# Kernel tuning notes

Hardware: AMD Instinct MI355X
Metric: run time of the kernel (lower is better)

Reference implementation:

```python
"""Two-layer hybrid bidirectional encoder trunk.

Layer 0 (even): one combined input projection feeds three parallel head groups
  A: global grouped-query attention, per-head RMS-normalised q/k, 2-D axial rotary
     positions (row = t // GRID_W on the first half of each head, column = t % GRID_W
     on the second half), swept in 128-query blocks;
  B: +-128-token windowed grouped-query attention with a learned per-head sink logit
     and a shared T5 relative-position bias (32 log-spaced buckets), banded blocks;
  M: 4-head cross-attention into the memory tokens,
  plus a SiLU gate path; gate * concat(A, B, M) -> one output projection.
Layer 1 (odd): one combined input projection feeds
  C: 2-D neighbourhood attention (min(8, ROWS) x 16 clamped window on the token grid,
     key rows gathered per query grid row, learned per-head 2-D offset bias);
  M: 4-head memory cross-attention,
  plus a SiLU gate path; gate * concat(C, M) -> one output projection.
Pre-RMSNorm, plain residual adds, final RMSNorm.

Inputs: x (BATCH, SEQ, D_MODEL), mem (BATCH, 256, D_MODEL), parameters.
Output: (BATCH, SEQ, D_MODEL).
"""
import math
import jax, jax.numpy as jnp
from jax import lax
import numpy as np

D_MODEL = 1024
BATCH = 8
SEQ = 4096
DEPTH = 2

GRID_W = 64
HEAD_DIM = 64
BLOCK = 128
A_HEADS = 8
A_KV = 2
B_HEADS = 8
B_KV = 2
WINDOW = 128
C_HEADS = 16
NA_ROWS = 8
NA_COLS = 16
MEM_LEN = 256
M_HEADS = 4
M_HEAD_DIM = 128
MEM_W = M_HEADS * M_HEAD_DIM
REL_BUCKETS = 32
REL_MAX_DIST = 128
ROPE_THETA = 10000.0
EPS = 1e-6
MIX_EVEN = A_HEADS * HEAD_DIM + B_HEADS * HEAD_DIM + MEM_W
MIX_ODD = C_HEADS * HEAD_DIM + MEM_W
SPLIT_EVEN = [A_HEADS * HEAD_DIM, A_KV * HEAD_DIM, A_KV * HEAD_DIM,
              B_HEADS * HEAD_DIM, B_KV * HEAD_DIM, B_KV * HEAD_DIM,
              MEM_W, MIX_EVEN]
SPLIT_ODD = [C_HEADS * HEAD_DIM, C_HEADS * HEAD_DIM, C_HEADS * HEAD_DIM,
             MEM_W, MIX_ODD]
IN_EVEN = sum(SPLIT_EVEN)
IN_ODD = sum(SPLIT_ODD)
N_EVEN = (DEPTH + 1) // 2
N_ODD = DEPTH // 2


def rmsnorm(x, g):
    xf = x.astype(jnp.float32)
    y = xf * lax.rsqrt(jnp.mean(xf * xf, axis=-1, keepdims=True) + EPS)
    return (y * g.astype(jnp.float32)).astype(x.dtype)


def split_cols(z, sizes):
    offs = [int(v) for v in np.cumsum(sizes)[:-1]]
    return jnp.split(z, offs, axis=-1)


def _rotate_axis(xa, ang):
    x1, x2 = jnp.split(xa, 2, axis=-1)
    c = jnp.cos(ang)[None, :, None, :]
    s = jnp.sin(ang)[None, :, None, :]
    return jnp.concatenate([x1 * c - x2 * s, x1 * s + x2 * c], axis=-1)


def rope_2d(x, row, col):
    half = x.shape[-1] // 2
    nf = half // 2
    freqs = jnp.power(ROPE_THETA, -jnp.arange(nf, dtype=jnp.float32) / nf)
    xf = x.astype(jnp.float32)
    ang_r = row.astype(jnp.float32)[:, None] * freqs
    ang_c = col.astype(jnp.float32)[:, None] * freqs
    out = jnp.concatenate([_rotate_axis(xf[..., :half], ang_r),
                           _rotate_axis(xf[..., half:], ang_c)], axis=-1)
    return out.astype(x.dtype)


def t5_bucket(rel):
    nb = REL_BUCKETS // 2
    max_exact = nb // 2
    ret = jnp.where(rel > 0, nb, 0)
    n = jnp.abs(rel)
    nf = jnp.maximum(n, 1).astype(jnp.float32)
    large = max_exact + (jnp.log(nf / max_exact) / math.log(REL_MAX_DIST / max_exact)
                         * (nb - max_exact)).astype(jnp.int32)
    large = jnp.minimum(large, nb - 1)
    return ret + jnp.where(n < max_exact, n, large)


def global_gqa(q, k, v):
    B, S, Hq, dh = q.shape
    Hkv = k.shape[2]
    G = Hq // Hkv
    nb = S // BLOCK
    scale = dh ** -0.5
    qb = q.reshape(B, nb, BLOCK, Hkv, G, dh).transpose(1, 0, 2, 3, 4, 5)

    def one(qblk):
        s = jnp.einsum('bqkgd,bskd->bkgqs', qblk, k).astype(jnp.float32) * scale
        p = jax.nn.softmax(s, axis=-1).astype(v.dtype)
        return jnp.einsum('bkgqs,bskd->bqkgd', p, v)

    o = lax.map(one, qb)
    return o.transpose(1, 0, 2, 3, 4, 5).reshape(B, S, Hq * dh)


def window_gqa(q, k, v, sink, rel_bias):
    B, S, Hq, dh = q.shape
    Hkv = k.shape[2]
    G = Hq // Hkv
    nb = S // BLOCK
    span = BLOCK + 2 * WINDOW
    scale = dh ** -0.5
    kp = jnp.pad(k, ((0, 0), (WINDOW, WINDOW), (0, 0), (0, 0)))
    vp = jnp.pad(v, ((0, 0), (WINDOW, WINDOW), (0, 0), (0, 0)))
    qpos = jnp.arange(BLOCK)
    kpos = jnp.arange(span) - WINDOW
    rel = kpos[None, :] - qpos[:, None]
    band = jnp.abs(rel) <= WINDOW
    bias = rel_bias.astype(jnp.float32)[t5_bucket(rel)]
    bias = bias.transpose(2, 0, 1).reshape(Hkv, G, BLOCK, span)
    sk = sink.astype(jnp.float32).reshape(Hkv, G)[None, :, :, None, None]
    qb = q.reshape(B, nb, BLOCK, Hkv, G, dh).transpose(1, 0, 2, 3, 4, 5)

    def one(args):
        i, qblk = args
        start = i * BLOCK
        kb = lax.dynamic_slice_in_dim(kp, start, span, axis=1)
        vb = lax.dynamic_slice_in_dim(vp, start, span, axis=1)
        apos = start + kpos
        valid = band & (apos >= 0)[None, :] & (apos < S)[None, :]
        s = jnp.einsum('bqkgd,bskd->bkgqs', qblk, kb).astype(jnp.float32) * scale + bias
        s = jnp.where(valid, s, -jnp.inf)
        m = jnp.maximum(jnp.max(s, axis=-1, keepdims=True), sk)
        p = jnp.exp(s - m)
        denom = jnp.sum(p, axis=-1, keepdims=True) + jnp.exp(sk - m)
        return jnp.einsum('bkgqs,bskd->bqkgd', (p / denom).astype(v.dtype), vb)

    o = lax.map(one, (jnp.arange(nb), qb))
    return o.transpose(1, 0, 2, 3, 4, 5).reshape(B, S, Hq * dh)


def neighborhood_attn(q, k, v, rpb):
    B, S, H, dh = q.shape
    rows = S // GRID_W
    kr = min(NA_ROWS, rows)
    scale = dh ** -0.5
    qg = q.reshape(B, rows, GRID_W, H, dh)
    kg = k.reshape(B, rows, GRID_W, H, dh)
    vg = v.reshape(B, rows, GRID_W, H, dh)
    col = jnp.arange(GRID_W)
    cs = jnp.clip(col - NA_COLS // 2, 0, GRID_W - NA_COLS)
    colmask = (col[None, :] >= cs[:, None]) & (col[None, :] < cs[:, None] + NA_COLS)
    dc = jnp.clip(col[None, :] - col[:, None] + NA_COLS - 1, 0, 2 * NA_COLS - 2)
    rpb_cols = rpb.astype(jnp.float32)[:, :, dc]

    def one(r):
        rs = jnp.clip(r - kr // 2, 0, rows - kr)
        kblk = lax.dynamic_slice_in_dim(kg, rs, kr, axis=1)
        vblk = lax.dynamic_slice_in_dim(vg, rs, kr, axis=1)
        qblk = lax.dynamic_index_in_dim(qg, r, axis=1, keepdims=False)
        dr = rs + jnp.arange(kr) - r + NA_ROWS - 1
        bias = jnp.take(rpb_cols, dr, axis=1).transpose(0, 2, 1, 3)
        s = jnp.einsum('bqhd,bikhd->bhqik', qblk, kblk).astype(jnp.float32) * scale + bias
        s = jnp.where(colmask[:, None, :], s, -jnp.inf)
        p = jax.nn.softmax(s.reshape(B, H, GRID_W, kr * GRID_W), axis=-1)
        p = p.reshape(B, H, GRID_W, kr, GRID_W).astype(v.dtype)
        return jnp.einsum('bhqik,bikhd->bqhd', p, vblk)

    o = lax.map(one, jnp.arange(rows))
    return o.transpose(1, 0, 2, 3, 4).reshape(B, S, H * dh)


def memory_attn(q, mk, mv):
    B, S, Hm, dm = q.shape
    s = jnp.einsum('bshd,bmhd->bhsm', q, mk).astype(jnp.float32) * (dm ** -0.5)
    p = jax.nn.softmax(s, axis=-1).astype(mv.dtype)
    return jnp.einsum('bhsm,bmhd->bshd', p, mv).reshape(B, S, Hm * dm)


def setup_inputs(seed: int = 0) -> dict:
    key = jax.random.key(seed)
    ks = jax.random.split(key, 16)
    f32 = jnp.float32
    nrm = lambda k, shp: jax.random.normal(k, shp, dtype=f32)
    return {
        "x": nrm(ks[0], (BATCH, SEQ, D_MODEL)),
        "mem": nrm(ks[1], (BATCH, MEM_LEN, D_MODEL)),
        "norm_gain": 1.0 + 0.05 * nrm(ks[2], (DEPTH, D_MODEL)),
        "mem_norm_gain": 1.0 + 0.05 * nrm(ks[3], (D_MODEL,)),
        "w_in_even": nrm(ks[4], (N_EVEN, D_MODEL, IN_EVEN)) * D_MODEL ** -0.5,
        "w_out_even": nrm(ks[5], (N_EVEN, MIX_EVEN, D_MODEL)) * MIX_EVEN ** -0.5,
        "q_norm_a": 1.0 + 0.05 * nrm(ks[6], (N_EVEN, HEAD_DIM)),
        "k_norm_a": 1.0 + 0.05 * nrm(ks[7], (N_EVEN, HEAD_DIM)),
        "sink_b": 0.5 * nrm(ks[8], (N_EVEN, B_HEADS)),
        "rel_bias": 0.5 * nrm(ks[9], (REL_BUCKETS, B_HEADS)),
        "w_in_odd": nrm(ks[10], (N_ODD, D_MODEL, IN_ODD)) * D_MODEL ** -0.5,
        "w_out_odd": nrm(ks[11], (N_ODD, MIX_ODD, D_MODEL)) * MIX_ODD ** -0.5,
        "rpb_c": 0.5 * nrm(ks[12], (N_ODD, C_HEADS, 2 * NA_ROWS - 1, 2 * NA_COLS - 1)),
        "w_mem_kv": nrm(ks[13], (DEPTH, D_MODEL, 2 * MEM_W)) * D_MODEL ** -0.5,
        "final_norm_gain": 1.0 + 0.05 * nrm(ks[14], (D_MODEL,)),
    }


def reference(x, mem, norm_gain, mem_norm_gain, w_in_even, w_out_even, q_norm_a, k_norm_a,
              sink_b, rel_bias, w_in_odd, w_out_odd, rpb_c, w_mem_kv, final_norm_gain):
    B, S, _ = x.shape
    t = jnp.arange(S)
    grid_row = t // GRID_W
    grid_col = t % GRID_W
    memn = rmsnorm(mem, mem_norm_gain)
    Mlen = mem.shape[1]
    for l in range(DEPTH):
        h = rmsnorm(x, norm_gain[l])
        mk, mv = jnp.split(memn @ w_mem_kv[l], 2, axis=-1)
        mk = mk.reshape(B, Mlen, M_HEADS, M_HEAD_DIM)
        mv = mv.reshape(B, Mlen, M_HEADS, M_HEAD_DIM)
        if l % 2 == 0:
            e = l // 2
            qa, ka, va, qb, kb, vb, qm, gate = split_cols(h @ w_in_even[e], SPLIT_EVEN)
            qa = rope_2d(rmsnorm(qa.reshape(B, S, A_HEADS, HEAD_DIM), q_norm_a[e]), grid_row, grid_col)
            ka = rope_2d(rmsnorm(ka.reshape(B, S, A_KV, HEAD_DIM), k_norm_a[e]), grid_row, grid_col)
            ya = global_gqa(qa, ka, va.reshape(B, S, A_KV, HEAD_DIM))
            yb = window_gqa(qb.reshape(B, S, B_HEADS, HEAD_DIM),
                            kb.reshape(B, S, B_KV, HEAD_DIM),
                            vb.reshape(B, S, B_KV, HEAD_DIM), sink_b[e], rel_bias)
            ym = memory_attn(qm.reshape(B, S, M_HEADS, M_HEAD_DIM), mk, mv)
            y = jnp.concatenate([ya, yb, ym], axis=-1) * jax.nn.silu(gate)
            x = x + y @ w_out_even[e]
        else:
            o = l // 2
            qc, kc, vc, qm, gate = split_cols(h @ w_in_odd[o], SPLIT_ODD)
            yc = neighborhood_attn(qc.reshape(B, S, C_HEADS, HEAD_DIM),
                                   kc.reshape(B, S, C_HEADS, HEAD_DIM),
                                   vc.reshape(B, S, C_HEADS, HEAD_DIM), rpb_c[o])
            ym = memory_attn(qm.reshape(B, S, M_HEADS, M_HEAD_DIM), mk, mv)
            y = jnp.concatenate([yc, ym], axis=-1) * jax.nn.silu(gate)
            x = x + y @ w_out_odd[o]
    return rmsnorm(x, final_norm_gain)
```

## Files before the change

### kernel.hip

```cpp
#include <hip/hip_runtime.h>
#include <hip/hip_bf16.h>
#include <cstdio>
#include <cstdint>
#include <cmath>

#define LAS __attribute__((address_space(3)))
#define DEV __device__ __forceinline__
typedef unsigned short bf16_t;
typedef short bf16x8 __attribute__((ext_vector_type(8)));
typedef short s16x4 __attribute__((ext_vector_type(4)));
typedef float f32x4 __attribute__((ext_vector_type(4)));
typedef float f32x16 __attribute__((ext_vector_type(16)));
typedef unsigned u32x4 __attribute__((ext_vector_type(4)));
typedef unsigned u32x2 __attribute__((ext_vector_type(2)));

constexpr int NB = 8, SEQ = 4096, DM = 1024, MTOK = NB * SEQ, MEML = 256;
constexpr int IN0 = 3584, IN1 = 5120, MIX = 1536;
constexpr float EPSN = 1e-6f;
constexpr float LOG2E = 1.4426950408889634f;
constexpr float C2_64 = 0.125f * LOG2E;
constexpr float C2_128 = 0.08838834764831845f * LOG2E;
constexpr int Z0_QA = 0, Z0_KA = 512, Z0_VA = 640, Z0_QB = 768, Z0_KB = 1280, Z0_VB = 1408, Z0_QM = 1536, Z0_G = 2048;
constexpr int Z1_QC = 0, Z1_KC = 1024, Z1_VC = 2048, Z1_QM = 3072, Z1_G = 3584;

// ... 534 lines not shown
    if(GK){DMA_K((t)+3,sl_cur);} if(GV){DMA_V((t)+1,sl_next);} \
    CMASK(C0,C1,t); \
    { float a=MX3(C0[0],C0[1],C1[0]),b=MX3(C0[2],C0[3],C1[1]); a=MX3(a,C1[2],C1[3]); \
      _Pragma("unroll") for(int r=4;r<16;r+=4){a=MX3(a,C0[r],C0[r+1]);b=MX3(b,C0[r+2],C0[r+3]);a=MX3(a,C1[r],C1[r+1]);b=MX3(b,C1[r+2],C1[r+3]);} \
      float rm=__builtin_fmaxf(a,b); { auto rr=__builtin_amdgcn_permlane32_swap(__float_as_uint(rm),__float_as_uint(rm),false,false); rm=__builtin_fmaxf(__uint_as_float(rr[0]),__uint_as_float(rr[1])); } \
      resc=false; \
      if(__builtin_expect(__any(rm>(float)THRL),0)){ const float dl=__builtin_fmaxf(rm,0.f); mhat+=dl; \
        _Pragma("unroll") for(int r=0;r<16;++r){C0[r]-=dl;C1[r]-=dl;} \
        _Pragma("unroll") for(int r=0;r<16;++r)negm[r]=-mhat; asm volatile("":"+v"(negm)); \
        const float f=__builtin_amdgcn_exp2f(-dl); l_reg*=f; if(hi==0)wsf[r32]=f; resc=true; } } \
    SBAR(); \
    GAPB(o[0]=__builtin_amdgcn_mfma_f32_32x32x16_bf16(PAF(0),VFR(0),o[0],0,0,0), C0,0); \
    GAPB(o[1]=__builtin_amdgcn_mfma_f32_32x32x16_bf16(PAF(0),VFR(4),o[1],0,0,0), C0,4); \
    KRD(GL,0); GAPB(o[0]=__builtin_amdgcn_mfma_f32_32x32x16_bf16(PAF(1),VFR(1),o[0],0,0,0), C0,8); \
    KRD(GL,1); GAPB(o[1]=__builtin_amdgcn_mfma_f32_32x32x16_bf16(PAF(1),VFR(5),o[1],0,0,0), C0,12); \
    KRD(GL,2); GAPB(o[0]=__builtin_amdgcn_mfma_f32_32x32x16_bf16(PAF(2),VFR(2),o[0],0,0,0), C1,0); \
    KRD(GL,3); GAPB(o[1]=__builtin_amdgcn_mfma_f32_32x32x16_bf16(PAF(2),VFR(6),o[1],0,0,0), C1,4); \
    GAPB(o[0]=__builtin_amdgcn_mfma_f32_32x32x16_bf16(PAF(3),VFR(3),o[0],0,0,0), C1,8); \
    GAPB(o[1]=__builtin_amdgcn_mfma_f32_32x32x16_bf16(PAF(3),VFR(7),o[1],0,0,0), C1,12); \
    }while(0)
  int t=1;
  #undef CMASK
  #define CMASK(P0,P1,t) do{}while(0)
  for(;t+5<NT;t+=2){
    STEP(pB0,pB1,pA0,pA1,t,true,true,true);     WAIT_BAR(2); RESC(); ROT();
    STEP(pA0,pA1,pB0,pB1,t+1,true,true,true);   WAIT_BAR(2); RESC(); ROT();
  }
  #undef CMASK
  #define CMASK(P0,P1,t) do{}while(0)
  #define ENDW(tt) do{ if((tt)+3<NT){WAIT_BAR(2);} else if((tt)+2<NT){WAIT_BAR(1);} else {WAIT_BAR(0);} }while(0)
  for(;t+1<NT;t+=2){
    STEP(pB0,pB1,pA0,pA1,t,(t+3<NT),(t+1<NT),(t+1<NT));       ENDW(t);   RESC(); ROT();
    STEP(pA0,pA1,pB0,pB1,t+1,(t+4<NT),(t+2<NT),(t+2<NT));     ENDW(t+1); RESC(); ROT();
  }
  STEP(pB0,pB1,pA0,pA1,NT-1,false,false,false); RESC();
  { float sacc=pB0[0]+pB0[1]; _Pragma("unroll") for(int r=2;r<16;++r)sacc+=pB0[r]; _Pragma("unroll") for(int r=0;r<16;++r)sacc+=pB1[r]; l_reg+=sacc;
    pw0=(u32x4){PKW(pB0,0),PKW(pB0,2),PKW(pB0,4),PKW(pB0,6)};pw1=(u32x4){PKW(pB0,8),PKW(pB0,10),PKW(pB0,12),PKW(pB0,14)};pw2=(u32x4){PKW(pB1,0),PKW(pB1,2),PKW(pB1,4),PKW(pB1,6)};pw3=(u32x4){PKW(pB1,8),PKW(pB1,10),PKW(pB1,12),PKW(pB1,14)};
    SBAR(); pv(o,vb0+sl_cur,PAF(0),PAF(1),PAF(2),PAF(3)); }
  #undef PKW
  #undef PAF
  #undef VFR
  #undef PIN
  #undef MX3
  #undef GAPA
  #undef GAPB
  #undef EX
  #undef VRD
  #undef KRD
  #undef STEP
  #undef ENDW
  {auto rr=__builtin_amdgcn_permlane32_swap(__float_as_uint(l_reg),__float_as_uint(l_reg),false,false);l_reg=__uint_as_float(rr[0])+__uint_as_float(rr[1]);}
  if(hi==0)wsf[32+r32]=l_reg;asm volatile("s_waitcnt lgkmcnt(0)":::"memory");
  float rli[16];
  #pragma unroll
  for(int r=0;r<16;++r)rli[r]=__builtin_amdgcn_rcpf(wsf[32+crow(r,hi)]);
  { LAS bf16*stg=(LAS bf16*)((LAS char*)shm+LDS_OST)+wid*2048;
    #pragma unroll
    for(int r=0;r<16;++r){const int orow=crow(r,hi);
      #pragma unroll
      for(int d0=0;d0<2;++d0)stg[orow*64+d0*32+r32]=(bf16)f2bf(o[d0][r]*rli[r]);}
    asm volatile("s_waitcnt lgkmcnt(0)":::"memory");
    #pragma unroll
    for(int i=0;i<4;++i){const int row=i*8+(lane>>3),ch=lane&7; const u32x4 v=*(const LAS u32x4*)(stg+row*64+ch*8);
      bf16*gp=Ow+(long)row*DM+ch*8; const u32x4 gv=*(const u32x4*)gp; u32x4 w;
      #pragma unroll
      for(int q_=0;q_<4;++q_)w[q_]=pk2(bflo(v[q_])*bflo(gv[q_]),bfhi(v[q_])*bfhi(gv[q_]));
      if(do_store)*(u32x4*)gp=w;} }
  asm volatile("s_waitcnt lgkmcnt(0)\n\ts_barrier":::"memory");
  #undef DMA_K
  #undef DMA_V
  #undef CMASK
  #undef START
  #undef RESC
  #undef ROT
}
constexpr int ATTN_LDS_BYTES=GA_LDS_BYTES;
#undef SBAR
#undef WAIT_BAR
}

namespace na {
typedef LAS const char* lds_cptr;
constexpr int SLOT = 16384, NS = 6, PD = 5, OFF_TAB = NS * SLOT;
constexpr float NEG_INF = -__builtin_huge_valf();
DEV int clip(int v, int a, int c) { return v < a ? a : (v > c ? c : v); }
__device__ __forceinline__ void unit(char* shm, const bf16_t* Zb, int h, int r0, bool do_store) {
    constexpr float THR = 8.0f;
    const int tid = threadIdx.x, lane = tid & 63, q = lane & 15, g = lane >> 4; const int wid = __builtin_amdgcn_readfirstlane(tid >> 6);
    const unsigned lds0 = (unsigned)(uintptr_t)shm; const lds_cptr shm3 = (lds_cptr)shm;
    LAS const float* ltab = (LAS const float*)(shm3 + OFF_TAB);
    const int rq = r0 + (wid >> 2), g4 = wid & 3, cq = 16 * g4 + q;
    const int kb = g4 == 0 ? 0 : (g4 == 1 ? 8 : (g4 == 2 ? 24 : 32));
    const int kr_lo = clip(r0 - 4, 0, 56), kr_hi = clip(r0 - 3, 0, 56) + 7, nt = kr_hi - kr_lo + 1;
    const int rs = clip(rq - 4, 0, 56), cs = clip(cq - 8, 0, 48);
    const bf16_t* Kb = Zb + Z1_KC + h * 64; const bf16_t* Vb = Zb + Z1_VC + h * 64;
    const bf16_t* Qrow = Zb + (long)(rq * 64 + cq) * IN1 + Z1_QC + h * 64;
    bf16x8 qf[2];
#pragma unroll
    for (int s_ = 0; s_ < 2; ++s_) qf[s_] = *reinterpret_cast<const bf16x8*>(Qrow + 32 * s_ + 8 * g);
    const long dsrc = (long)(8 * wid + (lane >> 3)) * IN1 + (((lane & 7) ^ (lane >> 3)) << 3);
#define NA_DMA(j, slotoff) do { const long tok_ = (long)(kr_lo + (j)) * 64 * IN1 + dsrc; \
    sa::glds16(Kb + tok_, (unsigned)__builtin_amdgcn_readfirstlane(lds0 + (slotoff) + wid * 1024)); \
    sa::glds16(Vb + tok_, (unsigned)__builtin_amdgcn_readfirstlane(lds0 + (slotoff) + 8192 + wid * 1024)); } while (0)
    NA_DMA(0, 0); NA_DMA(1, SLOT); NA_DMA(2, 2 * SLOT); NA_DMA(3, 3 * SLOT); NA_DMA(4, 4 * SLOT);
    float mhat = 0.f, l_reg = 0.f; bool started = false;
    f32x4 OT[4];
#pragma unroll
    for (int d = 0; d < 4; ++d) OT[d] = (f32x4){0.f, 0.f, 0.f, 0.f};
    f32x4 negm = (f32x4){0.f, 0.f, 0.f, 0.f};
    const int mb = kb + 4 * g - cs;
    const int tbase = kb - cq + 31 + 4 * g;
    const int koff0 = (kb + q) * 128 + ((g ^ (q & 7)) << 4), koff1 = (kb + q) * 128 + (((4 + g) ^ (q & 7)) << 4);
    const int vrow = kb + 4 * g + (q >> 2), vx = vrow & 7, vp = q & 3;
    unsigned voff[4];
#pragma unroll
    for (int db = 0; db < 4; ++db) voff[db] = (unsigned)(8192 + vrow * 128 + (((2 * db + (vp >> 1)) ^ vx) << 4) + (vp & 1) * 8);
    int so = 0, sop = PD * SLOT;
    for (int j = 0; j < nt; ++j) {
        const int nafter = (nt - 1 - j) < (PD - 1) ? (nt - 1 - j) : (PD - 1);
        if (nafter == 4) asm volatile("s_waitcnt vmcnt(8) lgkmcnt(0)\n\ts_barrier" ::: "memory");
        else if (nafter == 3) asm volatile("s_waitcnt vmcnt(6) lgkmcnt(0)\n\ts_barrier" ::: "memory");
        else if (nafter == 2) asm volatile("s_waitcnt vmcnt(4) lgkmcnt(0)\n\ts_barrier" ::: "memory");
        else if (nafter == 1) asm volatile("s_waitcnt vmcnt(2) lgkmcnt(0)\n\ts_barrier" ::: "memory");
        else asm volatile("s_waitcnt vmcnt(0) lgkmcnt(0)\n\ts_barrier" ::: "memory");
        if (j + PD < nt) NA_DMA(j + PD, sop);
        const int kr = kr_lo + j;
        if (kr >= rs && kr <= rs + 7) {
            const lds_cptr kp = shm3 + so;
            const bf16x8 a00 = *(const LAS bf16x8*)(kp + koff0), a01 = *(const LAS bf16x8*)(kp + koff0 + 2048), a10 = *(const LAS bf16x8*)(kp + koff1), a11 = *(const LAS bf16x8*)(kp + koff1 + 2048);
            f32x4 S0 = __builtin_amdgcn_mfma_f32_16x16x32_bf16(a00, qf[0], negm, 0, 0, 0); S0 = __builtin_amdgcn_mfma_f32_16x16x32_bf16(a10, qf[1], S0, 0, 0, 0);
            f32x4 S1 = __builtin_amdgcn_mfma_f32_16x16x32_bf16(a01, qf[0], negm, 0, 0, 0); S1 = __builtin_amdgcn_mfma_f32_16x16x32_bf16(a11, qf[1], S1, 0, 0, 0);
            LAS const float* tp = ltab + (kr - rq + 7) * 64 + tbase;
#pragma unroll
            for (int r = 0; r < 4; ++r) {
                S0[r] = ((unsigned)(mb + r) < 16u) ? S0[r] + tp[r] : NEG_INF;
                S1[r] = ((unsigned)(mb + 16 + r) < 16u) ? S1[r] + tp[16 + r] : NEG_INF; }
            float rm = fmaxf(fmaxf(fmaxf(S0[0], S0[1]), fmaxf(S0[2], S0[3])), fmaxf(fmaxf(S1[0], S1[1]), fmaxf(S1[2], S1[3])));
            rm = fmaxf(rm, __shfl_xor(rm, 16)); rm = fmaxf(rm, __shfl_xor(rm, 32));
            if (!started) {
                const float dl = (rm == NEG_INF) ? 0.f : rm; mhat = dl;
#pragma unroll
                for (int r = 0; r < 4; ++r) { S0[r] -= dl; S1[r] -= dl; negm[r] = -mhat; }
                started = true;
            } else if (__any(rm > THR)) {
                const float dl = fmaxf(rm, 0.f); mhat += dl;
                const float fs = __builtin_amdgcn_exp2f(-dl); l_reg *= fs;
#pragma unroll
                for (int r = 0; r < 4; ++r) { S0[r] -= dl; S1[r] -= dl; negm[r] = -mhat; }
#pragma unroll
                for (int d = 0; d < 4; ++d) OT[d] = OT[d] * fs;
            }
#pragma unroll
            for (int r = 0; r < 4; ++r) { S0[r] = __builtin_amdgcn_exp2f(S0[r]); S1[r] = __builtin_amdgcn_exp2f(S1[r]); }
            l_reg += ((S0[0] + S0[1]) + (S0[2] + S0[3])) + ((S1[0] + S1[1]) + (S1[2] + S1[3]));
            u32x4 pw; pw[0] = pk2(S0[0], S0[1]); pw[1] = pk2(S0[2], S0[3]); pw[2] = pk2(S1[0], S1[1]); pw[3] = pk2(S1[2], S1[3]);
            const bf16x8 pf = __builtin_bit_cast(bf16x8, pw);
            const unsigned vb = lds0 + (unsigned)so;
            s16x4 lo[4], hv[4];
#pragma unroll
            for (int db = 0; db < 4; ++db) {
                asm volatile("ds_read_b64_tr_b16 %0, %1" : "=&v"(lo[db]) : "v"(vb + voff[db]) : "memory");
                asm volatile("ds_read_b64_tr_b16 %0, %1 offset:2048" : "=&v"(hv[db]) : "v"(vb + voff[db]) : "memory"); }
            asm volatile("s_waitcnt lgkmcnt(0)" ::: "memory"); __builtin_amdgcn_sched_barrier(0);
#pragma unroll
            for (int db = 0; db < 4; ++db) {
                const bf16x8 vf = (bf16x8){lo[db][0], lo[db][1], lo[db][2], lo[db][3], hv[db][0], hv[db][1], hv[db][2], hv[db][3]};
                OT[db] = __builtin_amdgcn_mfma_f32_16x16x32_bf16(vf, pf, OT[db], 0, 0, 0);
            }
        }
        so = so == (NS - 1) * SLOT ? 0 : so + SLOT; sop = sop == (NS - 1) * SLOT ? 0 : sop + SLOT;
    }
#undef NA_DMA
    l_reg += __shfl_xor(l_reg, 16); l_reg += __shfl_xor(l_reg, 32);
    const float rl = 1.0f / l_reg;
    bf16_t* gp = (bf16_t*)Zb + (long)(rq * 64 + cq) * IN1 + Z1_G + h * 64 + 4 * g;
#pragma unroll
    for (int db = 0; db < 4; ++db) { const u32x2 gv = *(const u32x2*)(gp + 16 * db); const f32x4 o = OT[db] * rl; u32x2 w;
        w.x = pk2(o[0] * bflo(gv.x), o[1] * bfhi(gv.x)); w.y = pk2(o[2] * bflo(gv.y), o[3] * bfhi(gv.y));
        if (do_store) *(u32x2*)(gp + 16 * db) = w; }
    asm volatile("s_waitcnt lgkmcnt(0)\n\ts_barrier" ::: "memory");
}
}


#define GAS __attribute__((address_space(1)))
#define XB_TMO      128
#define XB_XCNT(j)  (256  + 64 * (j))
#define XB_XSUB(j)  (1280 + 64 * (j))
#define XB_XGEN(j)  (2304 + 64 * (j))
#define XB_TOP      3328
#define XB_TOPGEN   3392
#define XCD_BAR_WORDS 3456
#define XB_SPIN_CAP (1u << 18)
__device__ __forceinline__ unsigned xb_ld(unsigned* p)              { return __hip_atomic_load(p, __ATOMIC_RELAXED, __HIP_MEMORY_SCOPE_AGENT); }
__device__ __forceinline__ unsigned xb_add(unsigned* p, unsigned v) { return __hip_atomic_fetch_add(p, v, __ATOMIC_RELAXED, __HIP_MEMORY_SCOPE_AGENT); }
__device__ __forceinline__ unsigned xb_xcc_id() { return (unsigned)__builtin_amdgcn_s_getreg((3 << 11) | 20) & 0xFu; }
#define XB_SPIN(cond, bar) do { unsigned _sp = 0; while (cond) { __builtin_amdgcn_s_sleep(1); \
    if ((++_sp & 255u) == 0u) { if (xb_ld(&(bar)[XB_TMO])) break; if (_sp > XB_SPIN_CAP) { atomicAdd(&(bar)[XB_TMO], 1u); break; } } } } while (0)
struct XcdBarrier { unsigned* bar; unsigned x; volatile LAS unsigned* st; };
__device__ __forceinline__ XcdBarrier xcd_barrier_post(unsigned* bar, volatile LAS unsigned* st) {
    XcdBarrier b; b.bar = bar; b.x = xb_xcc_id(); b.st = st;
    if (threadIdx.x == 0) (void)xb_add(&bar[XB_XCNT(b.x)], 1u);
    return b;
}
__device__ __forceinline__ void xcd_barrier_complete(unsigned* bar, unsigned x, unsigned& nloc, unsigned& nx) {
    const unsigned G = gridDim.x * gridDim.y * gridDim.z;
    unsigned sum, cnt, mine, sp = 0u;
    for (;;) {
        sum = 0u; cnt = 0u; mine = 0u;
#pragma unroll
        for (unsigned j = 0; j < 16; ++j) { const unsigned c = xb_ld(&bar[XB_XCNT(j)]); sum += c; cnt += (c > 0u) ? 1u : 0u; mine = (j == x) ? c : mine; }
        if (sum == G) break;
        __builtin_amdgcn_s_sleep(1);
        if ((++sp & 255u) == 0u) { if (xb_ld(&bar[XB_TMO])) break; if (sp > XB_SPIN_CAP) { atomicAdd(&bar[XB_TMO], 1u); break; } }
    }
    nloc = mine > 0u ? mine : 1u; nx = cnt > 0u ? cnt : 1u;
}
__device__ __forceinline__ void xcd_barrier(const XcdBarrier& b) {
    asm volatile("s_waitcnt vmcnt(0)" ::: "memory");
    __syncthreads();
    if (threadIdx.x == 0) {
        unsigned* bar = b.bar;
        __builtin_amdgcn_s_waitcnt(0);
        unsigned nloc = b.st[0], nx = b.st[1];
        if (nloc == 0u) { xcd_barrier_complete(bar, b.x, nloc, nx); b.st[0] = nloc; b.st[1] = nx; }
        const unsigned old = xb_add(&bar[XB_XSUB(b.x)], 1u);
        const unsigned gen = old / nloc;
        if (old + 1u == (gen + 1u) * nloc) {
            __builtin_amdgcn_fence(__ATOMIC_RELEASE, "agent");
            asm volatile("s_waitcnt vmcnt(0)" ::: "memory");
            const unsigned og = xb_add(&bar[XB_TOP], 1u);
            const unsigned tg = og / nx;
            if (og + 1u == (tg + 1u) * nx) xb_add(&bar[XB_TOPGEN], 1u);
            else XB_SPIN(xb_ld(&bar[XB_TOPGEN]) == tg, bar);
            __builtin_amdgcn_fence(__ATOMIC_ACQUIRE, "agent");
            xb_add(&bar[XB_XGEN(b.x)], 1u);
            asm volatile("s_waitcnt vmcnt(0)" ::: "memory");
        } else {
            XB_SPIN(xb_ld(&bar[XB_XGEN(b.x)]) == gen, bar);
            __builtin_amdgcn_fence(__ATOMIC_ACQUIRE, "agent");
            asm volatile("s_waitcnt vmcnt(0)" ::: "memory");
        }
    }
    __syncthreads();
}
constexpr int NWAVES = 8;
#ifndef PROBE_REP
#define PROBE_REP 0
#endif
struct Args { const float* in[15]; float* out; unsigned char* ws; int ph_lo, ph_hi; };

DEV void transpose_item(const float* W, int N, int K, bf16_t* WT, int k0, int n0, int dst_row0, const float* gain, LAS float* scr, int lane) {
#pragma unroll 8
    for (int i = 0; i < 32; ++i) { const int kk = 2 * i + (lane >> 5); scr[kk * 33 + (lane & 31)] = W[(size_t)(k0 + kk) * N + n0 + (lane & 31)]; }
    asm volatile("s_waitcnt lgkmcnt(0)" ::: "memory");
    const int c = lane & 7;
    float gk[8];
#pragma unroll
    for (int i = 0; i < 8; ++i) gk[i] = gain ? gain[k0 + 8 * c + i] : 1.0f;
#pragma unroll
    for (int j = 0; j < 4; ++j) { const int n = (lane >> 3) + 8 * j; const LAS float* s = scr + (8 * c) * 33 + n;
        u32x4 o; o.x = pk2(s[0 * 33] * gk[0], s[1 * 33] * gk[1]); o.y = pk2(s[2 * 33] * gk[2], s[3 * 33] * gk[3]); o.z = pk2(s[4 * 33] * gk[4], s[5 * 33] * gk[5]); o.w = pk2(s[6 * 33] * gk[6], s[7 * 33] * gk[7]);
        *(u32x4*)(WT + (size_t)(dst_row0 + n) * K + k0 + 8 * c) = o; }
// ... 82 lines not shown
#if PROBE_REP & 2
    if (IN(1)) {
        { pg8::Gemm g{XB, WIN0, MTOK, IN0, DM, DM}; pg8::StaticOrder S; S.init(MTOK, IN0, G, bx);
          pg8::EpiIn E{Z, IN0, SSQ0, 0, q_norm, k_norm, tab};
          pg8::gemm_phase<pg8::EpiIn, pg8::StaticOrder, true>(ldsl, g, S, E); }
        { pg8::Gemm g{MEMN, WMKV, NB * MEML, 2 * DM, DM, DM}; pg8::StaticOrder S; S.init(NB * MEML, 2 * DM, G, bx);
          pg8::EpiPlain E{MKV, 2 * DM};
          pg8::gemm_phase<pg8::EpiPlain, pg8::StaticOrder, true>(ldsl, g, S, E); }
    }
#endif
    if (IN(1)) {
        { pg8::Gemm g{XB, WIN0, MTOK, IN0, DM, DM}; pg8::StaticOrder S; S.init(MTOK, IN0, G, bx);
          pg8::EpiIn E{Z, IN0, SSQ0, 0, q_norm, k_norm, tab};
          pg8::gemm_phase<pg8::EpiIn, pg8::StaticOrder, true>(ldsl, g, S, E); }
        { pg8::Gemm g{MEMN, WMKV, NB * MEML, 2 * DM, DM, DM}; pg8::StaticOrder S; S.init(NB * MEML, 2 * DM, G, bx);
          pg8::EpiPlain E{MKV, 2 * DM};
          pg8::gemm_phase<pg8::EpiPlain, pg8::StaticOrder, true>(ldsl, g, S, E); }
    }
    SEAM(1);

    if (IN(2)) {
        LAS float* ltab = (LAS float*)(ldsl + LDS_TAB_OFF);
        for (int i = tid; i < 8 * 384; i += NWAVES * 64) ltab[i] = tab[TAB_BIASB + i];
        __syncthreads();
        const int r32 = lane & 31, hi = lane >> 5;
        { constexpr int NU = NB * 8 * 16; const int per = (NU + G - 1) / G;
          for (int rep_ = 0; rep_ < ((PROBE_REP & 4) ? 2 : 1); ++rep_) { const bool st_ = (rep_ == ((PROBE_REP & 4) ? 1 : 0)) || args.ph_hi > 100;
          for (int uid = vcu * per; uid < NU && uid < (vcu + 1) * per; ++uid) {
              const int qb = uid & 15, h = (uid >> 4) & 7, b = uid >> 7, kvh = h >> 2;
              const size_t rowb = (size_t)b * SEQ;
              const bf16_t* Qw = Z + (rowb + qb * 256 + wave * 32) * IN0 + Z0_QA + h * 64;
              ga::attn_unit<8>(Qw, Z + rowb * IN0 + Z0_KA + kvh * 64, Z + rowb * IN0 + Z0_VA + kvh * 64, Z + (rowb + qb * 256 + wave * 32) * IN0 + Z0_G + h * 64, (char*)lds, st_);
          } } }
        { constexpr int NU = NB * 2 * 64; const int per = (NU + G - 1) / G;
          for (int rep_ = 0; rep_ < ((PROBE_REP & 8) ? 2 : 1); ++rep_) { const bool st_ = (rep_ == ((PROBE_REP & 8) ? 1 : 0)) || args.ph_hi > 100;
          for (int uid = vcu * per; uid < NU && uid < (vcu + 1) * per; ++uid) {
              const int qc = uid & 63, kvh = (uid >> 6) & 1, b = uid >> 7; const int q0 = qc * 64, h = kvh * 4 + (wave >> 1);
              const size_t rowb = (size_t)b * SEQ; const int qpos0 = q0 + 32 * (wave & 1);
              const int t_lo = q0 - 128 < 0 ? 0 : q0 - 128, t_hi = q0 + 192 > SEQ ? SEQ : q0 + 192;
              sa::FWindow f{t_lo, qpos0, sink_b[h] * LOG2E, ltab + h * 384, r32, hi};
              sa::unit<64, sa::FWindow>((char*)lds, Z + (rowb + qpos0) * IN0 + Z0_QB + h * 64, IN0, Z + rowb * IN0 + Z0_KB + kvh * 64, Z + rowb * IN0 + Z0_VB + kvh * 64, IN0, (t_hi - t_lo) / 64, f,
                                        Z + (rowb + qpos0) * IN0 + Z0_G + 512 + h * 64, IN0, st_);
          } } }
        { constexpr int NU = NB * 4 * 16; const int per = (NU + G - 1) / G;
          for (int rep_ = 0; rep_ < ((PROBE_REP & 16) ? 2 : 1); ++rep_) { const bool st_ = (rep_ == ((PROBE_REP & 16) ? 1 : 0)) || args.ph_hi > 100;
          for (int uid = vcu * per; uid < NU && uid < (vcu + 1) * per; ++uid) {
              const int qb = uid & 15, hm = (uid >> 4) & 3, b = uid >> 6; const size_t rowb = (size_t)b * SEQ;
              sa::FDense f;
              sa::unit<128, sa::FDense>((char*)lds, Z + (rowb + qb * 256 + wave * 32) * IN0 + Z0_QM + hm * 128, IN0, MKV + (size_t)b * MEML * 2048 + hm * 128, MKV + (size_t)b * MEML * 2048 + 512 + hm * 128, 2048, MEML / 64, f,
                                        Z + (rowb + qb * 256 + wave * 32) * IN0 + Z0_G + 1024 + hm * 128, IN0, st_);
          } } }
    }
    SEAM(2);

#if PROBE_REP & 32
    if (IN(3)) {
        pg8::Gemm g{Z + Z0_G, WOUT0, MTOK, DM, MIX, IN0}; pg8::StaticOrder S; S.init(MTOK, DM, G, bx);
        pg8::EpiOut E{x, out, XB, SSQ1};
        pg8::gemm_phase<pg8::EpiOut, pg8::StaticOrder, true>(ldsl, g, S, E);
    }
#endif
    if (IN(3)) {
        pg8::Gemm g{Z + Z0_G, WOUT0, MTOK, DM, MIX, IN0}; pg8::StaticOrder S; S.init(MTOK, DM, G, bx);
        pg8::EpiOut E{x, out, XB, SSQ1};
        pg8::gemm_phase<pg8::EpiOut, pg8::StaticOrder, true>(ldsl, g, S, E);
    }
    SEAM(3);

#if PROBE_REP & 64
    if (IN(4)) {
        pg8::Gemm g{XB, WIN1, MTOK, IN1, DM, DM}; pg8::StaticOrder S; S.init(MTOK, IN1, G, bx);
        pg8::EpiIn E{Z, IN1, SSQ1, 1, q_norm, k_norm, tab};
        pg8::gemm_phase<pg8::EpiIn, pg8::StaticOrder, true>(ldsl, g, S, E);
    }
#endif
    if (IN(4)) {
        pg8::Gemm g{XB, WIN1, MTOK, IN1, DM, DM}; pg8::StaticOrder S; S.init(MTOK, IN1, G, bx);
        pg8::EpiIn E{Z, IN1, SSQ1, 1, q_norm, k_norm, tab};
        pg8::gemm_phase<pg8::EpiIn, pg8::StaticOrder, true>(ldsl, g, S, E);
    }
    SEAM(4);

    if (IN(5)) {
        { constexpr int NU = NB * 16 * 32; const int per = (NU + G - 1) / G;
          for (int rep_ = 0; rep_ < ((PROBE_REP & 128) ? 2 : 1); ++rep_) { const bool st_ = (rep_ == ((PROBE_REP & 128) ? 1 : 0)) || args.ph_hi > 100;
          int cur_h = -1;
          for (int it = 0; it < per; ++it) {
              const int uid = (G == 256) ? (((vcu >> 5) * per + it) * 32 + (vcu & 31)) : (vcu * per + it);
              if (uid >= NU) break;
              const int rp = uid & 31, h = (uid >> 5) & 15, b = uid >> 9;
              if (h != cur_h) {
                  LAS float* lt = (LAS float*)(ldsl + na::OFF_TAB);
                  for (int i = tid; i < 15 * 64; i += NWAVES * 64) { const int dr = i >> 6, dc = (i & 63) - 16; lt[i] = (dc >= 0 && dc < 31) ? tab[TAB_RPB + (h * 15 + dr) * 32 + dc] : 0.f; }
                  cur_h = h;
                  asm volatile("s_waitcnt vmcnt(0) lgkmcnt(0)\n\ts_barrier" ::: "memory");
              }
              na::unit((char*)lds, Z + (size_t)b * SEQ * IN1, h, 2 * rp, st_);
          } } }
        { constexpr int NU = NB * 4 * 16; const int per = (NU + G - 1) / G;
          for (int rep_ = 0; rep_ < ((PROBE_REP & 256) ? 2 : 1); ++rep_) { const bool st_ = (rep_ == ((PROBE_REP & 256) ? 1 : 0)) || args.ph_hi > 100;
          for (int uid = vcu * per; uid < NU && uid < (vcu + 1) * per; ++uid) {
              const int qb = uid & 15, hm = (uid >> 4) & 3, b = uid >> 6; const size_t rowb = (size_t)b * SEQ;
              sa::FDense f;
              sa::unit<128, sa::FDense>((char*)lds, Z + (rowb + qb * 256 + wave * 32) * IN1 + Z1_QM + hm * 128, IN1, MKV + (size_t)b * MEML * 2048 + 1024 + hm * 128, MKV + (size_t)b * MEML * 2048 + 1024 + 512 + hm * 128, 2048, MEML / 64, f,
                                        Z + (rowb + qb * 256 + wave * 32) * IN1 + Z1_G + 1024 + hm * 128, IN1, st_);
          } } }
    }
    SEAM(5);

    if (IN(6)) {
        pg8::Gemm g{Z + Z1_G, WOUT1, MTOK, DM, MIX, IN1}; pg8::StaticOrder S; S.init(MTOK, DM, G, bx);
        pg8::EpiOut E{out, out, XB, SSQ2};
        pg8::gemm_phase<pg8::EpiOut, pg8::StaticOrder, true>(ldsl, g, S, E);
    }
    SEAM(6);

    if (IN(7)) {
        for (int m = gw; m < MTOK; m += NGW) {
            f32x4* xr = (f32x4*)(out + (size_t)m * DM) + lane; const f32x4* gr = (const f32x4*)fin_gain + lane;
            float s = lane < 16 ? SSQ2[(size_t)m * 16 + lane] : 0.f; s = wave_sum(s);
            const float rstd = 1.0f / sqrtf(s * (1.0f / DM) + EPSN);
#pragma unroll
            for (int j = 0; j < 4; ++j) { const f32x4 v = xr[64 * j]; xr[64 * j] = v * rstd * gr[64 * j]; }
        }
    }
#undef IN
#undef SEAM
}

#ifndef MK_N_LAUNCHES
#define MK_N_LAUNCHES 1
#endif
extern "C" void kernel_launch(void* const* d_in, const int* in_sizes, int n_in, void* d_out, int out_size, void* d_ws, size_t ws_size, hipStream_t stream) {
    static int grid = 0;
    if (grid == 0) {
        if (n_in != 15 || out_size != MTOK * DM || ws_size < WS_END) { fprintf(stderr, "kernel_launch: unexpected shapes (n_in %d out %d ws %zu)\n", n_in, out_size, ws_size); grid = -1; return; }
        int dev = 0, cus = 0, per_cu = 0;
        hipGetDevice(&dev); hipDeviceGetAttribute(&cus, hipDeviceAttributeMultiprocessorCount, dev);
        hipFuncSetAttribute((const void*)fwd_kernel, hipFuncAttributeMaxDynamicSharedMemorySize, LDS_BYTES);
        hipOccupancyMaxActiveBlocksPerMultiprocessor(&per_cu, (const void*)fwd_kernel, NWAVES * 64, LDS_BYTES);
        (void)hipGetLastError();
        if (per_cu < 1) { fprintf(stderr, "kernel_launch: occupancy query says %d blocks per CU\n", per_cu); per_cu = 1; }
        grid = cus;
    }
    if (grid < 0) return;
    Args a{};
    for (int i = 0; i < 15; ++i) a.in[i] = (const float*)d_in[i];
    a.out = (float*)d_out; a.ws = (unsigned char*)d_ws;
    if (hipMemsetAsync((char*)d_ws + WS_CTL, 0, CTL_ZERO_BYTES, stream) != hipSuccess) { fprintf(stderr, "kernel_launch: memset of the control words failed\n"); return; }
    if (MK_N_LAUNCHES == 1) {
        a.ph_lo = 0; a.ph_hi = 8;
        hipLaunchKernelGGL(fwd_kernel, dim3(grid), dim3(NWAVES * 64), LDS_BYTES, stream, a);
    } else {
        for (int p = 0; p < 8; ++p) { a.ph_lo = p; a.ph_hi = p + 1; hipLaunchKernelGGL(fwd_kernel, dim3(grid), dim3(NWAVES * 64), LDS_BYTES, stream, a); }
    }
}
```

Measured before the change: 1.706 ms.

## Stream neighbourhood-attention units through one continuous DMA pipeline with staged Q/gate

Replaces the per-unit neighbourhood attention call with a persistent stream that pipelines async global-to-LDS loads across consecutive units. Q and gate tiles now go through the same ring buffer, so the pipeline no longer drains and refills at every unit boundary. The relative-position bias table for all 16 heads is loaded into LDS once instead of being reloaded on every head change. The cross-lane reductions switch from shuffles to permlane swaps, and the rescale logic is made branch-light. In exchange, each unit moves two extra slot stages through LDS, and the index bookkeeping becomes more complex.

```diff
diff --git a/kernel.hip b/kernel.hip
--- a/kernel.hip
+++ b/kernel.hip
@@ -640,103 +640,132 @@
 namespace na {
 typedef LAS const char* lds_cptr;
 constexpr int SLOT = 16384, NS = 6, PD = 5, OFF_TAB = NS * SLOT;
+constexpr int TAB_FLOATS = 16 + 16 * 15 * 32 + 16;
 constexpr float NEG_INF = -__builtin_huge_valf();
 DEV int clip(int v, int a, int c) { return v < a ? a : (v > c ? c : v); }
-__device__ __forceinline__ void unit(char* shm, const bf16_t* Zb, int h, int r0, bool do_store) {
+struct CUnit { int b, h, r0, kr_lo, nt; };
+DEV CUnit cunit(int it, int vcu, int G, int per) {
+    const int uid = (G == 256) ? (((vcu >> 5) * per + it) * 32 + (vcu & 31)) : (vcu * per + it);
+    CUnit u; u.r0 = 2 * (uid & 31); u.h = (uid >> 5) & 15; u.b = uid >> 9; u.kr_lo = clip(u.r0 - 4, 0, 56); u.nt = clip(u.r0 - 3, 0, 56) + 7 - u.kr_lo + 1; return u;
+}
+__device__ __forceinline__ void stream(char* shm, const bf16_t* Z, int vcu, int G, int per, int nun, bool do_store) {
     constexpr float THR = 8.0f;
     const int tid = threadIdx.x, lane = tid & 63, q = lane & 15, g = lane >> 4; const int wid = __builtin_amdgcn_readfirstlane(tid >> 6);
     const unsigned lds0 = (unsigned)(uintptr_t)shm; const lds_cptr shm3 = (lds_cptr)shm;
-    LAS const float* ltab = (LAS const float*)(shm3 + OFF_TAB);
-    const int rq = r0 + (wid >> 2), g4 = wid & 3, cq = 16 * g4 + q;
+    LAS const float* ltab = (LAS const float*)(shm3 + OFF_TAB) + 16;
+    const int g4 = wid & 3, cq = 16 * g4 + q, rloc = 64 * (wid >> 2) + cq;
     const int kb = g4 == 0 ? 0 : (g4 == 1 ? 8 : (g4 == 2 ? 24 : 32));
-    const int kr_lo = clip(r0 - 4, 0, 56), kr_hi = clip(r0 - 3, 0, 56) + 7, nt = kr_hi - kr_lo + 1;
-    const int rs = clip(rq - 4, 0, 56), cs = clip(cq - 8, 0, 48);
-    const bf16_t* Kb = Zb + Z1_KC + h * 64; const bf16_t* Vb = Zb + Z1_VC + h * 64;
-    const bf16_t* Qrow = Zb + (long)(rq * 64 + cq) * IN1 + Z1_QC + h * 64;
-    bf16x8 qf[2];
-#pragma unroll
-    for (int s_ = 0; s_ < 2; ++s_) qf[s_] = *reinterpret_cast<const bf16x8*>(Qrow + 32 * s_ + 8 * g);
+    const int cs = clip(cq - 8, 0, 48);
+    const int mb = kb + 4 * g - cs;
+    const int tbase = kb - cq + 15 + 4 * g;
+    const int koff0 = (kb + q) * 128 + ((g ^ (q & 7)) << 4), koff1 = (kb + q) * 128 + (((4 + g) ^ (q & 7)) << 4);
+    const int qoff0 = rloc * 128 + ((g ^ (q & 7)) << 4), qoff1 = rloc * 128 + (((4 + g) ^ (q & 7)) << 4);
+    const int vrow = kb + 4 * g + (q >> 2), vx = vrow & 7, vp = q & 3;
+    unsigned voff[4], goff[4];
+#pragma unroll
+    for (int db = 0; db < 4; ++db) { voff[db] = (unsigned)(8192 + vrow * 128 + (((2 * db + (vp >> 1)) ^ vx) << 4) + (vp & 1) * 8);
+        goff[db] = (unsigned)(rloc * 128 + (((2 * db + (g >> 1)) ^ (q & 7)) << 4) + (g & 1) * 8); }
     const long dsrc = (long)(8 * wid + (lane >> 3)) * IN1 + (((lane & 7) ^ (lane >> 3)) << 3);
-#define NA_DMA(j, slotoff) do { const long tok_ = (long)(kr_lo + (j)) * 64 * IN1 + dsrc; \
-    sa::glds16(Kb + tok_, (unsigned)__builtin_amdgcn_readfirstlane(lds0 + (slotoff) + wid * 1024)); \
-    sa::glds16(Vb + tok_, (unsigned)__builtin_amdgcn_readfirstlane(lds0 + (slotoff) + 8192 + wid * 1024)); } while (0)
-    NA_DMA(0, 0); NA_DMA(1, SLOT); NA_DMA(2, 2 * SLOT); NA_DMA(3, 3 * SLOT); NA_DMA(4, 4 * SLOT);
-    float mhat = 0.f, l_reg = 0.f; bool started = false;
-    f32x4 OT[4];
+    int iu = 0, ik = 0, si = 0, issued = 0; CUnit ip = cunit(0, vcu, G, per);
+#define NA_ISSUE() do { if (iu < nun) { \
+        const bf16_t* zb_ = Z + (size_t)ip.b * SEQ * IN1 + ip.h * 64; const bf16_t* pa_; const bf16_t* pb_; \
+        if (ik == 0) { pa_ = zb_ + (long)(ip.r0 * 64) * IN1 + Z1_QC; pb_ = pa_ + 64L * IN1; } \
+        else if (ik == ip.nt + 1) { pa_ = zb_ + (long)(ip.r0 * 64) * IN1 + Z1_G; pb_ = pa_ + 64L * IN1; } \
+        else { pa_ = zb_ + (long)((ip.kr_lo + ik - 1) * 64) * IN1 + Z1_KC; pb_ = pa_ + (Z1_VC - Z1_KC); } \
+        sa::glds16(pa_ + dsrc, (unsigned)__builtin_amdgcn_readfirstlane(lds0 + si + wid * 1024)); \
+        sa::glds16(pb_ + dsrc, (unsigned)__builtin_amdgcn_readfirstlane(lds0 + si + 8192 + wid * 1024)); \
+        ++issued; si = si == (NS - 1) * SLOT ? 0 : si + SLOT; \
+        if (++ik == ip.nt + 2) { ik = 0; ++iu; if (iu < nun) ip = cunit(iu, vcu, G, per); } } } while (0)
+#pragma unroll 1
+    for (int k = 0; k < PD; ++k) NA_ISSUE();
+    int s = 0, so = 0;
+    bf16x8 qf[2]; float mhat = 0.f, l_reg = 0.f; bool started = false;
+    f32x4 OT[4]; f32x4 negm = (f32x4){0.f, 0.f, 0.f, 0.f};
 #pragma unroll
     for (int d = 0; d < 4; ++d) OT[d] = (f32x4){0.f, 0.f, 0.f, 0.f};
-    f32x4 negm = (f32x4){0.f, 0.f, 0.f, 0.f};
-    const int mb = kb + 4 * g - cs;
-    const int tbase = kb - cq + 31 + 4 * g;
-    const int koff0 = (kb + q) * 128 + ((g ^ (q & 7)) << 4), koff1 = (kb + q) * 128 + (((4 + g) ^ (q & 7)) << 4);
-    const int vrow = kb + 4 * g + (q >> 2), vx = vrow & 7, vp = q & 3;
-    unsigned voff[4];
-#pragma unroll
-    for (int db = 0; db < 4; ++db) voff[db] = (unsigned)(8192 + vrow * 128 + (((2 * db + (vp >> 1)) ^ vx) << 4) + (vp & 1) * 8);
-    int so = 0, sop = PD * SLOT;
-    for (int j = 0; j < nt; ++j) {
-        const int nafter = (nt - 1 - j) < (PD - 1) ? (nt - 1 - j) : (PD - 1);
-        if (nafter == 4) asm volatile("s_waitcnt vmcnt(8) lgkmcnt(0)\n\ts_barrier" ::: "memory");
-        else if (nafter == 3) asm volatile("s_waitcnt vmcnt(6) lgkmcnt(0)\n\ts_barrier" ::: "memory");
-        else if (nafter == 2) asm volatile("s_waitcnt vmcnt(4) lgkmcnt(0)\n\ts_barrier" ::: "memory");
-        else if (nafter == 1) asm volatile("s_waitcnt vmcnt(2) lgkmcnt(0)\n\ts_barrier" ::: "memory");
-        else asm volatile("s_waitcnt vmcnt(0) lgkmcnt(0)\n\ts_barrier" ::: "memory");
-        if (j + PD < nt) NA_DMA(j + PD, sop);
-        const int kr = kr_lo + j;
-        if (kr >= rs && kr <= rs + 7) {
+#pragma unroll 1
+    for (int it = 0; it < nun; ++it) {
+        const CUnit u = cunit(it, vcu, G, per);
+        const int rq = u.r0 + (wid >> 2), rs = clip(rq - 4, 0, 56);
+        LAS const float* tabh = ltab + u.h * 480 + tbase;
+        const int L = u.nt + 2;
+#pragma unroll 1
+        for (int k = 0; k < L; ++k) {
+            const int nafter = issued - 1 - s;
+            if (nafter == 4) asm volatile("s_waitcnt vmcnt(8) lgkmcnt(0)\n\ts_barrier" ::: "memory");
+            else if (nafter == 3) asm volatile("s_waitcnt vmcnt(6) lgkmcnt(0)\n\ts_barrier" ::: "memory");
+            else if (nafter == 2) asm volatile("s_waitcnt vmcnt(4) lgkmcnt(0)\n\ts_barrier" ::: "memory");
+            else if (nafter == 1) asm volatile("s_waitcnt vmcnt(2) lgkmcnt(0)\n\ts_barrier" ::: "memory");
+            else asm volatile("s_waitcnt vmcnt(0) lgkmcnt(0)\n\ts_barrier" ::: "memory");
+            NA_ISSUE();
             const lds_cptr kp = shm3 + so;
-            const bf16x8 a00 = *(const LAS bf16x8*)(kp + koff0), a01 = *(const LAS bf16x8*)(kp + koff0 + 2048), a10 = *(const LAS bf16x8*)(kp + koff1), a11 = *(const LAS bf16x8*)(kp + koff1 + 2048);
-            f32x4 S0 = __builtin_amdgcn_mfma_f32_16x16x32_bf16(a00, qf[0], negm, 0, 0, 0); S0 = __builtin_amdgcn_mfma_f32_16x16x32_bf16(a10, qf[1], S0, 0, 0, 0);
-            f32x4 S1 = __builtin_amdgcn_mfma_f32_16x16x32_bf16(a01, qf[0], negm, 0, 0, 0); S1 = __builtin_amdgcn_mfma_f32_16x16x32_bf16(a11, qf[1], S1, 0, 0, 0);
-            LAS const float* tp = ltab + (kr - rq + 7) * 64 + tbase;
-#pragma unroll
-            for (int r = 0; r < 4; ++r) {
-                S0[r] = ((unsigned)(mb + r) < 16u) ? S0[r] + tp[r] : NEG_INF;
-                S1[r] = ((unsigned)(mb + 16 + r) < 16u) ? S1[r] + tp[16 + r] : NEG_INF; }
-            float rm = fmaxf(fmaxf(fmaxf(S0[0], S0[1]), fmaxf(S0[2], S0[3])), fmaxf(fmaxf(S1[0], S1[1]), fmaxf(S1[2], S1[3])));
-            rm = fmaxf(rm, __shfl_xor(rm, 16)); rm = fmaxf(rm, __shfl_xor(rm, 32));
-            if (!started) {
-                const float dl = (rm == NEG_INF) ? 0.f : rm; mhat = dl;
-#pragma unroll
-                for (int r = 0; r < 4; ++r) { S0[r] -= dl; S1[r] -= dl; negm[r] = -mhat; }
-                started = true;
-            } else if (__any(rm > THR)) {
-                const float dl = fmaxf(rm, 0.f); mhat += dl;
-                const float fs = __builtin_amdgcn_exp2f(-dl); l_reg *= fs;
-#pragma unroll
-                for (int r = 0; r < 4; ++r) { S0[r] -= dl; S1[r] -= dl; negm[r] = -mhat; }
-#pragma unroll
-                for (int d = 0; d < 4; ++d) OT[d] = OT[d] * fs;
+            if (k == 0) {
+                qf[0] = *(const LAS bf16x8*)(kp + qoff0); qf[1] = *(const LAS bf16x8*)(kp + qoff1);
+                mhat = 0.f; l_reg = 0.f; started = false;
+#pragma unroll
+                for (int d = 0; d < 4; ++d) OT[d] = (f32x4){0.f, 0.f, 0.f, 0.f};
+                negm = (f32x4){0.f, 0.f, 0.f, 0.f};
+            } else if (k <= u.nt) {
+                const int kr = u.kr_lo + k - 1;
+                if (kr >= rs && kr <= rs + 7) {
+                    const bf16x8 a00 = *(const LAS bf16x8*)(kp + koff0), a01 = *(const LAS bf16x8*)(kp + koff0 + 2048), a10 = *(const LAS bf16x8*)(kp + koff1), a11 = *(const LAS bf16x8*)(kp + koff1 + 2048);
+                    f32x4 S0 = __builtin_amdgcn_mfma_f32_16x16x32_bf16(a00, qf[0], negm, 0, 0, 0); S0 = __builtin_amdgcn_mfma_f32_16x16x32_bf16(a10, qf[1], S0, 0, 0, 0);
+                    f32x4 S1 = __builtin_amdgcn_mfma_f32_16x16x32_bf16(a01, qf[0], negm, 0, 0, 0); S1 = __builtin_amdgcn_mfma_f32_16x16x32_bf16(a11, qf[1], S1, 0, 0, 0);
+                    LAS const float* tp = tabh + (kr - rq + 7) * 32;
+                    float bt[8];
+#pragma unroll
+                    for (int r = 0; r < 4; ++r) { bt[r] = tp[r]; bt[4 + r] = tp[16 + r]; }
+                    asm volatile("" : "+v"(bt[0]), "+v"(bt[1]), "+v"(bt[2]), "+v"(bt[3]), "+v"(bt[4]), "+v"(bt[5]), "+v"(bt[6]), "+v"(bt[7]));
+#pragma unroll
+                    for (int r = 0; r < 4; ++r) {
+                        const float x0 = S0[r] + bt[r], x1 = S1[r] + bt[4 + r];
+                        S0[r] = ((unsigned)(mb + r) < 16u) ? x0 : NEG_INF;
+                        S1[r] = ((unsigned)(mb + 16 + r) < 16u) ? x1 : NEG_INF; }
+                    float rm = fmaxf(fmaxf(fmaxf(S0[0], S0[1]), fmaxf(S0[2], S0[3])), fmaxf(fmaxf(S1[0], S1[1]), fmaxf(S1[2], S1[3])));
+                    { auto r1 = __builtin_amdgcn_permlane16_swap(__float_as_uint(rm), __float_as_uint(rm), false, false); rm = fmaxf(__uint_as_float(r1[0]), __uint_as_float(r1[1]));
+                      auto r2 = __builtin_amdgcn_permlane32_swap(__float_as_uint(rm), __float_as_uint(rm), false, false); rm = fmaxf(__uint_as_float(r2[0]), __uint_as_float(r2[1])); }
+                    const bool mv = __any(rm > THR);
+                    const float dl = started ? (mv ? fmaxf(rm, 0.f) : 0.f) : ((rm == NEG_INF) ? 0.f : rm);
+                    const float fs = started ? __builtin_amdgcn_exp2f(-dl) : 1.0f;
+                    mhat += dl; l_reg *= fs; started = true;
+#pragma unroll
+                    for (int r = 0; r < 4; ++r) { S0[r] -= dl; S1[r] -= dl; negm[r] = -mhat; }
+#pragma unroll
+                    for (int d = 0; d < 4; ++d) OT[d] = OT[d] * fs;
+#pragma unroll
+                    for (int r = 0; r < 4; ++r) { S0[r] = __builtin_amdgcn_exp2f(S0[r]); S1[r] = __builtin_amdgcn_exp2f(S1[r]); }
+                    l_reg += ((S0[0] + S0[1]) + (S0[2] + S0[3])) + ((S1[0] + S1[1]) + (S1[2] + S1[3]));
+                    u32x4 pw; pw[0] = pk2(S0[0], S0[1]); pw[1] = pk2(S0[2], S0[3]); pw[2] = pk2(S1[0], S1[1]); pw[3] = pk2(S1[2], S1[3]);
+                    const bf16x8 pf = __builtin_bit_cast(bf16x8, pw);
+                    const unsigned vb = lds0 + (unsigned)so;
+                    s16x4 lo[4], hv[4];
+#pragma unroll
+                    for (int db = 0; db < 4; ++db) {
+                        asm volatile("ds_read_b64_tr_b16 %0, %1" : "=&v"(lo[db]) : "v"(vb + voff[db]) : "memory");
+                        asm volatile("ds_read_b64_tr_b16 %0, %1 offset:2048" : "=&v"(hv[db]) : "v"(vb + voff[db]) : "memory"); }
+                    asm volatile("s_waitcnt lgkmcnt(0)" ::: "memory"); __builtin_amdgcn_sched_barrier(0);
+#pragma unroll
+                    for (int db = 0; db < 4; ++db) {
+                        const bf16x8 vf = (bf16x8){lo[db][0], lo[db][1], lo[db][2], lo[db][3], hv[db][0], hv[db][1], hv[db][2], hv[db][3]};
+                        OT[db] = __builtin_amdgcn_mfma_f32_16x16x32_bf16(vf, pf, OT[db], 0, 0, 0);
+                    }
+                }
+            } else {
+                float lt = l_reg;
+                { auto r1 = __builtin_amdgcn_permlane16_swap(__float_as_uint(lt), __float_as_uint(lt), false, false); lt = __uint_as_float(r1[0]) + __uint_as_float(r1[1]);
+                  auto r2 = __builtin_amdgcn_permlane32_swap(__float_as_uint(lt), __float_as_uint(lt), false, false); lt = __uint_as_float(r2[0]) + __uint_as_float(r2[1]); }
+                const float rl = 1.0f / lt;
+                bf16_t* gp = (bf16_t*)Z + ((size_t)u.b * SEQ + u.r0 * 64 + rloc) * IN1 + Z1_G + u.h * 64 + 4 * g;
+#pragma unroll
+                for (int db = 0; db < 4; ++db) { const u32x2 gv = *(const LAS u32x2*)(kp + goff[db]); const f32x4 o = OT[db] * rl; u32x2 w;
+                    w.x = pk2(o[0] * bflo(gv.x), o[1] * bfhi(gv.x)); w.y = pk2(o[2] * bflo(gv.y), o[3] * bfhi(gv.y));
+                    if (do_store) *(u32x2*)(gp + 16 * db) = w; }
             }
-#pragma unroll
-            for (int r = 0; r < 4; ++r) { S0[r] = __builtin_amdgcn_exp2f(S0[r]); S1[r] = __builtin_amdgcn_exp2f(S1[r]); }
-            l_reg += ((S0[0] + S0[1]) + (S0[2] + S0[3])) + ((S1[0] + S1[1]) + (S1[2] + S1[3]));
-            u32x4 pw; pw[0] = pk2(S0[0], S0[1]); pw[1] = pk2(S0[2], S0[3]); pw[2] = pk2(S1[0], S1[1]); pw[3] = pk2(S1[2], S1[3]);
-            const bf16x8 pf = __builtin_bit_cast(bf16x8, pw);
-            const unsigned vb = lds0 + (unsigned)so;
-            s16x4 lo[4], hv[4];
-#pragma unroll
-            for (int db = 0; db < 4; ++db) {
-                asm volatile("ds_read_b64_tr_b16 %0, %1" : "=&v"(lo[db]) : "v"(vb + voff[db]) : "memory");
-                asm volatile("ds_read_b64_tr_b16 %0, %1 offset:2048" : "=&v"(hv[db]) : "v"(vb + voff[db]) : "memory"); }
-            asm volatile("s_waitcnt lgkmcnt(0)" ::: "memory"); __builtin_amdgcn_sched_barrier(0);
-#pragma unroll
-            for (int db = 0; db < 4; ++db) {
-                const bf16x8 vf = (bf16x8){lo[db][0], lo[db][1], lo[db][2], lo[db][3], hv[db][0], hv[db][1], hv[db][2], hv[db][3]};
-                OT[db] = __builtin_amdgcn_mfma_f32_16x16x32_bf16(vf, pf, OT[db], 0, 0, 0);
-            }
+            ++s; so = so == (NS - 1) * SLOT ? 0 : so + SLOT;
         }
-        so = so == (NS - 1) * SLOT ? 0 : so + SLOT; sop = sop == (NS - 1) * SLOT ? 0 : sop + SLOT;
-    }
-#undef NA_DMA
-    l_reg += __shfl_xor(l_reg, 16); l_reg += __shfl_xor(l_reg, 32);
-    const float rl = 1.0f / l_reg;
-    bf16_t* gp = (bf16_t*)Zb + (long)(rq * 64 + cq) * IN1 + Z1_G + h * 64 + 4 * g;
-#pragma unroll
-    for (int db = 0; db < 4; ++db) { const u32x2 gv = *(const u32x2*)(gp + 16 * db); const f32x4 o = OT[db] * rl; u32x2 w;
-        w.x = pk2(o[0] * bflo(gv.x), o[1] * bfhi(gv.x)); w.y = pk2(o[2] * bflo(gv.y), o[3] * bfhi(gv.y));
-        if (do_store) *(u32x2*)(gp + 16 * db) = w; }
-    asm volatile("s_waitcnt lgkmcnt(0)\n\ts_barrier" ::: "memory");
+    }
+#undef NA_ISSUE
+    asm volatile("s_waitcnt vmcnt(0) lgkmcnt(0)\n\ts_barrier" ::: "memory");
 }
 }
 
@@ -985,21 +1014,12 @@
     SEAM(4);
 
     if (IN(5)) {
-        { constexpr int NU = NB * 16 * 32; const int per = (NU + G - 1) / G;
+        { constexpr int NU = NB * 16 * 32; const int per = (NU + G - 1) / G; int nun = NU - vcu * per; nun = nun < 0 ? 0 : (nun > per ? per : nun);
+          LAS float* lt = (LAS float*)(ldsl + na::OFF_TAB);
+          for (int i = tid; i < na::TAB_FLOATS; i += NWAVES * 64) { const int e = i - 16; lt[i] = (e >= 0 && e < 16 * 15 * 32) ? tab[TAB_RPB + e] : 0.f; }
+          asm volatile("s_waitcnt vmcnt(0) lgkmcnt(0)\n\ts_barrier" ::: "memory");
           for (int rep_ = 0; rep_ < ((PROBE_REP & 128) ? 2 : 1); ++rep_) { const bool st_ = (rep_ == ((PROBE_REP & 128) ? 1 : 0)) || args.ph_hi > 100;
-          int cur_h = -1;
-          for (int it = 0; it < per; ++it) {
-              const int uid = (G == 256) ? (((vcu >> 5) * per + it) * 32 + (vcu & 31)) : (vcu * per + it);
-              if (uid >= NU) break;
-              const int rp = uid & 31, h = (uid >> 5) & 15, b = uid >> 9;
-              if (h != cur_h) {
-                  LAS float* lt = (LAS float*)(ldsl + na::OFF_TAB);
-                  for (int i = tid; i < 15 * 64; i += NWAVES * 64) { const int dr = i >> 6, dc = (i & 63) - 16; lt[i] = (dc >= 0 && dc < 31) ? tab[TAB_RPB + (h * 15 + dr) * 32 + dc] : 0.f; }
-                  cur_h = h;
-                  asm volatile("s_waitcnt vmcnt(0) lgkmcnt(0)\n\ts_barrier" ::: "memory");
-              }
-              na::unit((char*)lds, Z + (size_t)b * SEQ * IN1, h, 2 * rp, st_);
-          } } }
+              na::stream((char*)lds, Z, vcu, G, per, nun, st_); } }
         { constexpr int NU = NB * 4 * 16; const int per = (NU + G - 1) / G;
           for (int rep_ = 0; rep_ < ((PROBE_REP & 256) ? 2 : 1); ++rep_) { const bool st_ = (rep_ == ((PROBE_REP & 256) ? 1 : 0)) || args.ph_hi > 100;
           for (int uid = vcu * per; uid < NU && uid < (vcu + 1) * per; ++uid) {
```

Result: faster. 1.673 ms (-2.0%).
